# Kernel optimization log

Measured on AMD Instinct MI355X. Metric: run time of the kernel, lower is better.

Reference implementation:

```python
import jax
import jax.numpy as jnp
from jax import lax

D_MODEL = 1024
BATCH = 2
SEQ = 8192
DEPTH = 4
DEC_BATCH = 32
DEC_SEQ = 1
PAST_LEN = 8192

N_HEADS = 8
HEAD_DIM = 64
D_ATTN = N_HEADS * HEAD_DIM
D_POOL = D_MODEL - D_ATTN
POOL_WINDOWS = (2, 4, 8, 16)
N_POOL_GROUPS = len(POOL_WINDOWS)
POOL_GROUP_DIM = D_POOL // N_POOL_GROUPS
POOL_BUF = max(POOL_WINDOWS) - 1
DILATION_PATTERNS = ((128, 1), (512, 4), (2048, 16))
MAX_WINDOW = max(w for w, _ in DILATION_PATTERNS)
BLOCK = 128
D_IN = 3 * D_ATTN + D_POOL
D_FF = 4 * D_MODEL
D_PLE = 256
EPS = 1e-6
NEG_INF = -1e30
ATTN_SCALE = HEAD_DIM ** -0.5


def rmsnorm(x, g):
    xf = x.astype(jnp.float32)
    y = xf * lax.rsqrt(jnp.mean(xf * xf, axis=-1, keepdims=True) + EPS)
    return (y * g.astype(jnp.float32)).astype(x.dtype)


def _project(xn, w_in):
    B, T, _ = xn.shape
    proj = xn @ w_in
    q = proj[..., :D_ATTN].reshape(B, T, N_HEADS, HEAD_DIM)
    k = proj[..., D_ATTN:2 * D_ATTN].reshape(B, T, N_HEADS, HEAD_DIM)
    v = proj[..., 2 * D_ATTN:3 * D_ATTN].reshape(B, T, N_HEADS, HEAD_DIM)
    u = proj[..., 3 * D_ATTN:]
    return q, k, v, u


def _dilated_attn_prompt(q, k, v, window, dil):
    B, S, H, E = q.shape
    span = window // dil
    lc = -(-S // (dil * BLOCK)) * BLOCK
    nb = lc // BLOCK
    pad = lc * dil - S

    def to_classes(t):
        t = jnp.pad(t, ((0, 0), (0, pad), (0, 0), (0, 0)))
        t = t.reshape(B, lc, dil, H, E).transpose(0, 2, 3, 1, 4)
        return t.reshape(B, dil, H, nb, BLOCK, E)

    def with_prev(t):
        prev = jnp.pad(t, ((0, 0), (0, 0), (0, 0), (1, 0), (0, 0), (0, 0)))[:, :, :, :nb]
        return jnp.concatenate([prev, t], axis=4)

    qb = to_classes(q)
    kb = with_prev(to_classes(k))
    vb = with_prev(to_classes(v))
    s = jnp.einsum('bdhnqe,bdhnke->bdhnqk', qb, kb).astype(jnp.float32) * ATTN_SCALE
    qi = jnp.arange(BLOCK)[:, None]
    kj = jnp.arange(2 * BLOCK)[None, :] - BLOCK
    rel = qi - kj
    key_idx = jnp.arange(nb)[:, None, None] * BLOCK + kj[None]
    mask = (rel >= 0) & (rel <= span) & (key_idx >= 0)
    s = jnp.where(mask, s, NEG_INF)
    m = jnp.max(s, axis=-1, keepdims=True)
    p = jnp.exp(s - m)
    den = jnp.sum(p, axis=-1)
    o = jnp.einsum('bdhnqk,bdhnke->bdhnqe', p, vb.astype(jnp.float32)) / den[..., None]
    lse = m[..., 0] + jnp.log(den)
    o = o.reshape(B, dil, H, lc, E).transpose(0, 3, 1, 2, 4).reshape(B, lc * dil, H, E)[:, :S]
    lse = lse.reshape(B, dil, H, lc).transpose(0, 3, 1, 2).reshape(B, lc * dil, H)[:, :S]
    return o, lse


def _dilated_attn_sample(q, k_ext, v_ext, window, dil):
    T = q.shape[1]
    n_hist = k_ext.shape[1] - T
    span = window // dil
    idx = (n_hist + jnp.arange(T))[:, None] - dil * jnp.arange(span + 1)[None, :]
    valid = idx >= 0
    idx = jnp.maximum(idx, 0)
    kg = k_ext[:, idx]
    vg = v_ext[:, idx]
    s = jnp.einsum('bthe,btkhe->bthk', q, kg).astype(jnp.float32) * ATTN_SCALE
    s = jnp.where(valid[None, :, None, :], s, NEG_INF)
    m = jnp.max(s, axis=-1, keepdims=True)
    p = jnp.exp(s - m)
    den = jnp.sum(p, axis=-1)
    o = jnp.einsum('bthk,btkhe->bthe', p, vg.astype(jnp.float32)) / den[..., None]
    lse = m[..., 0] + jnp.log(den)
    return o, lse


def _pool_mix(u_ext, n_new, pool_w, pool_scale):
    B, R, _ = u_ext.shape
    uf = u_ext.astype(jnp.float32)
    cs = jnp.pad(jnp.cumsum(uf, axis=1), ((0, 0), (1, 0), (0, 0)))
    rows = jnp.arange(R - n_new, R)
    cur = uf[:, R - n_new:]
    groups = []
    for g, w in enumerate(POOL_WINDOWS):
        sl = slice(g * POOL_GROUP_DIM, (g + 1) * POOL_GROUP_DIM)
        lo = jnp.maximum(rows + 1 - w, 0)
        cnt = (rows + 1 - lo).astype(jnp.float32)
        mean = (cs[:, rows + 1, sl] - cs[:, lo, sl]) / cnt[None, :, None]
        groups.append(mean - cur[..., sl])
    z = jnp.stack(groups, axis=2)
    y = jnp.einsum('bngc,gcd->bngd', z, pool_w.astype(jnp.float32))
    y = y.reshape(B, n_new, D_POOL) * pool_scale.astype(jnp.float32)
    return y.astype(u_ext.dtype)


def _mixer_out(outs, lses, pooled, w_out):
    wts = jax.nn.softmax(jnp.stack(lses, axis=0), axis=0)
    attn = jnp.einsum('gbth,gbthe->bthe', wts, jnp.stack(outs, axis=0))
    B, T = attn.shape[:2]
    attn = attn.reshape(B, T, D_ATTN).astype(pooled.dtype)
    return jnp.concatenate([attn, pooled], axis=-1) @ w_out


def _mlp(h, g, w_up, w_down):
    a = jax.nn.relu(rmsnorm(h, g) @ w_up)
    return (a * a) @ w_down


def _ple(h, p, g, w_gate, w_ple):
    gate = jax.nn.sigmoid(rmsnorm(h, g) @ w_gate)
    return (p @ w_ple) * gate


def setup_inputs(seed: int = 0) -> dict:
    key = jax.random.key(seed)
    ks = jax.random.split(key, 20)
    nrm = jax.random.normal
    w_buf = min(MAX_WINDOW, PAST_LEN)
    return {
        'x_prompt': nrm(ks[0], (BATCH, SEQ, D_MODEL), jnp.float32),
        'x_sample': nrm(ks[1], (DEC_BATCH, DEC_SEQ, D_MODEL), jnp.float32),
        'cache_attn_kv': nrm(ks[2], (DEPTH, DEC_BATCH, w_buf, 2, N_HEADS, HEAD_DIM), jnp.float32),
        'state_pool': nrm(ks[3], (DEPTH, DEC_BATCH, POOL_BUF, D_POOL), jnp.float32),
        'p_prompt': nrm(ks[4], (DEPTH, BATCH, SEQ, D_PLE), jnp.float32),
        'p_sample': nrm(ks[5], (DEPTH, DEC_BATCH, DEC_SEQ, D_PLE), jnp.float32),
        'norm_attn_g': 1.0 + 0.05 * nrm(ks[6], (DEPTH, D_MODEL), jnp.float32),
        'w_in': nrm(ks[7], (DEPTH, D_MODEL, D_IN), jnp.float32) * D_MODEL ** -0.5,
        'pool_w': nrm(ks[8], (DEPTH, N_POOL_GROUPS, POOL_GROUP_DIM, POOL_GROUP_DIM), jnp.float32) * POOL_GROUP_DIM ** -0.5,
        'pool_scale': 1.0 + 0.1 * nrm(ks[9], (DEPTH, D_POOL), jnp.float32),
        'w_out': nrm(ks[10], (DEPTH, D_MODEL, D_MODEL), jnp.float32) * D_MODEL ** -0.5,
        'norm_mlp_g': 1.0 + 0.05 * nrm(ks[11], (DEPTH, D_MODEL), jnp.float32),
        'w_up': nrm(ks[12], (DEPTH, D_MODEL, D_FF), jnp.float32) * D_MODEL ** -0.5,
        'w_down': nrm(ks[13], (DEPTH, D_FF, D_MODEL), jnp.float32) * D_FF ** -0.5,
        'ple_norm_g': 1.0 + 0.05 * nrm(ks[14], (DEPTH, D_MODEL), jnp.float32),
        'w_ple_gate': nrm(ks[15], (DEPTH, D_MODEL, D_MODEL), jnp.float32) * D_MODEL ** -0.5,
        'w_ple': nrm(ks[16], (DEPTH, D_PLE, D_MODEL), jnp.float32) * D_PLE ** -0.5,
        'final_norm_g': 1.0 + 0.05 * nrm(ks[17], (D_MODEL,), jnp.float32),
    }


def reference(x_prompt, x_sample, cache_attn_kv, state_pool, p_prompt, p_sample,
              norm_attn_g, w_in, pool_w, pool_scale, w_out, norm_mlp_g, w_up, w_down,
              ple_norm_g, w_ple_gate, w_ple, final_norm_g):
    hp = x_prompt
    hs = x_sample
    S = x_prompt.shape[1]
    T = x_sample.shape[1]
    kv_keep = min(MAX_WINDOW, S)
    kv_p_list, kv_s_list, pool_p_list, pool_s_list = [], [], [], []
    for i in range(DEPTH):
        q, k, v, u = _project(rmsnorm(hp, norm_attn_g[i]), w_in[i])
        outs, lses = [], []
        for window, dil in DILATION_PATTERNS:
            o, l = _dilated_attn_prompt(q, k, v, window, dil)
            outs.append(o)
            lses.append(l)
        pooled = _pool_mix(u, S, pool_w[i], pool_scale[i])
        hp = hp + _mixer_out(outs, lses, pooled, w_out[i])
        hp = hp + _mlp(hp, norm_mlp_g[i], w_up[i], w_down[i])
        hp = hp + _ple(hp, p_prompt[i], ple_norm_g[i], w_ple_gate[i], w_ple[i])
        kv_p_list.append(jnp.stack([k, v], axis=2)[:, S - kv_keep:])
        pool_p_list.append(u[:, S - POOL_BUF:])

        q, k, v, u = _project(rmsnorm(hs, norm_attn_g[i]), w_in[i])
        kv_c = cache_attn_kv[i].astype(k.dtype)
        k_ext = jnp.concatenate([kv_c[:, :, 0], k], axis=1)
        v_ext = jnp.concatenate([kv_c[:, :, 1], v], axis=1)
        outs, lses = [], []
        for window, dil in DILATION_PATTERNS:
            o, l = _dilated_attn_sample(q, k_ext, v_ext, window, dil)
            outs.append(o)
            lses.append(l)
        u_ext = jnp.concatenate([state_pool[i].astype(u.dtype), u], axis=1)
        pooled = _pool_mix(u_ext, T, pool_w[i], pool_scale[i])
        hs = hs + _mixer_out(outs, lses, pooled, w_out[i])
        hs = hs + _mlp(hs, norm_mlp_g[i], w_up[i], w_down[i])
        hs = hs + _ple(hs, p_sample[i], ple_norm_g[i], w_ple_gate[i], w_ple[i])
        kv_s_list.append(jnp.stack([k, v], axis=2))
        pool_s_list.append(u_ext[:, -POOL_BUF:])

    y_prompt = rmsnorm(hp, final_norm_g)
    y_sample = rmsnorm(hs, final_norm_g)
    kv_prompt = jnp.stack(kv_p_list, axis=0)
    kv_sample = jnp.stack(kv_s_list, axis=0)
    pool_prompt = jnp.stack(pool_p_list, axis=0)
    pool_sample = jnp.stack(pool_s_list, axis=0)
    return (y_prompt, y_sample, kv_prompt, kv_sample, pool_prompt, pool_sample)
```

## Files before the change

### kernel.hip

```cpp
#include <hip/hip_runtime.h>
#include <cstdio>
#include <cstdint>
#ifndef MK_SPLIT
#define MK_SPLIT 0
#endif
constexpr int NWAVES = 8;

constexpr int NL = 4, NB = 2, SEQ = 8192, M = NB * SEQ, D = 1024, DIN = 2048, DFF = 4096, DPLE = 256, SB = 32, WBUF = 2048, PBUF = 15, DP = 512;
constexpr float QSCALE = 0.125f * 1.4426950408889634f;
constexpr int N_PHASES = 2 + 6 * NL;
constexpr size_t O_YP = 0, O_YS = (size_t)M * D, O_KVP = O_YS + (size_t)SB * D, O_KVS = O_KVP + (size_t)NL * NB * WBUF * 1024, O_PP = O_KVS + (size_t)NL * SB * 1024,
                 O_PS = O_PP + (size_t)NL * NB * PBUF * DP, O_END = O_PS + (size_t)NL * SB * PBUF * DP;
static_assert(O_END == 34762752, "d_out size");

constexpr size_t MiB = 1u << 20, KiB = 1u << 10;
constexpr size_t WS_CTL = 0, CTL_ZERO_BYTES = 1 * MiB;
constexpr size_t WS_W = 2 * MiB, W_LAYER = 25 * MiB;
constexpr size_t W_IN = 0, W_OUT = 4 * MiB, W_UP = 6 * MiB, W_DN = 14 * MiB, W_GT = 22 * MiB, W_PL = 24 * MiB;
constexpr size_t WS_HB0 = 104 * MiB, WS_HB1 = 136 * MiB;
constexpr size_t WS_H = 168 * MiB;
constexpr size_t WS_QKVU = 232 * MiB;
constexpr size_t WS_AO = 296 * MiB;
constexpr size_t WS_ACT = 328 * MiB;
constexpr size_t WS_PE = 456 * MiB;
// ... 109 lines not shown
        const bool kvt = (u.pn >= 2) && (u.pn < 6) && ((u.pm & 31) >= 24);
        const bool plt = (u.pn >= 6) && ((u.pm & 31) == 31);
#pragma unroll
        for (int ai = 0; ai < 2; ++ai)
#pragma unroll
            for (int m = 0; m < 4; ++m) { const int row = row0 + ai * HALF + m * 16, t = t0 + ai * HALF + m * 16;
                const float rs = row_rstd(ss, row);
#pragma unroll
                for (int bj = 0; bj < 2; ++bj) { const int col = col0 + bj * HALF;
                    const f32x4 v0 = acc[ai][bj][m][0] * rs, v1 = acc[ai][bj][m][1] * rs;
                    *(u32x4*)(O + (size_t)row * 2048 + col) = pack8(v0 * sc, v1 * sc);
                    if (kvt) { float* p = kv_out + ((size_t)(b * 2048 + (t - 6144)) * 1024 + (col - 512)); *(f32x4*)p = v0; *(f32x4*)(p + 4) = v1; }
                    if (plt && t >= 8177) { float* p = pool_out + ((size_t)(b * 15 + (t - 8177)) * 512 + (col - 1536)); *(f32x4*)p = v0; *(f32x4*)(p + 4) = v1; } } }
    }
};
struct EpiUp {
    static constexpr bool PERM = true, AFTER_DRAIN = false;
    int l;
    __device__ __forceinline__ void operator()(const f32x4 (&acc)[2][2][4][2], const Unit& u, int wr, int wc, int fr, int fq) const {
        asm volatile("" : "+v"(fr), "+v"(fq));
        unsigned char* ws = KWS();
        bf16_t* O = (bf16_t*)(ws + WS_ACT); const float* ss = (const float*)(ws + WS_SS) + (size_t)M * 4;
        const int row0 = u.pm * BM + wr * 64 + fr, col0 = u.pn * BM + wc * 32 + 8 * fq;
#pragma unroll
        for (int ai = 0; ai < 2; ++ai)
#pragma unroll
            for (int m = 0; m < 4; ++m) { const int row = row0 + ai * HALF + m * 16;
                const float rs = row_rstd(ss, row);
#pragma unroll
                for (int bj = 0; bj < 2; ++bj) {
                    f32x4 v0 = acc[ai][bj][m][0] * rs, v1 = acc[ai][bj][m][1] * rs;
#pragma unroll
                    for (int e = 0; e < 4; ++e) { const float a = fmaxf(v0[e], 0.f), c = fmaxf(v1[e], 0.f); v0[e] = a * a; v1[e] = c * c; }
                    *(u32x4*)(O + (size_t)row * 4096 + col0 + bj * HALF) = pack8(v0, v1); } }
    }
};
__device__ __forceinline__ void ss_finish(PG8_LAS unsigned char* lds, float* ssout, const Unit& u) {
    asm volatile("s_waitcnt lgkmcnt(0)" ::: "memory"); __builtin_amdgcn_s_barrier(); asm volatile("" ::: "memory");
    if (threadIdx.x < 256) { const f32x4 p = *(const PG8_LAS f32x4*)(lds + threadIdx.x * 16); ssout[(size_t)(u.pm * BM + threadIdx.x) * 4 + u.pn] = (p[0] + p[1]) + (p[2] + p[3]); }
}
struct EpiRes {
    static constexpr bool PERM = true, AFTER_DRAIN = true;
    int l, which;
    __device__ __forceinline__ void fused(f32x4 (&acc)[2][2][4][2], const Unit& u, int wr, int wc, int fr, int fq, PG8_LAS unsigned char* lds, int wid, int lane) const {
        asm volatile("" : "+v"(fr), "+v"(fq));
        unsigned char* ws = KWS();
        float* out = (float*)(ws + WS_H); const float* base = (which == 0 && l == 0) ? KIN(0) : (const float*)out;
        bf16_t* hb = (bf16_t*)(ws + ((l & 1) ? WS_HB1 : WS_HB0)); float* ssout = (float*)(ws + WS_SS) + (size_t)(1 + which) * M * 4;
        PG8_LAS float* P = (PG8_LAS float*)lds;
        const int row0 = u.pm * BM + wr * 64 + fr, col0 = u.pn * BM + wc * 32 + 8 * fq;
#pragma unroll
        for (int ai = 0; ai < 2; ++ai)
#pragma unroll
            for (int m = 0; m < 4; ++m) { const size_t off = (size_t)(row0 + ai * HALF + m * 16) * 1024 + col0; float q = 0.f;
#pragma unroll
                for (int bj = 0; bj < 2; ++bj) {
                    const f32x4 o0 = *(const f32x4*)(base + off + bj * HALF) + acc[ai][bj][m][0], o1 = *(const f32x4*)(base + off + bj * HALF + 4) + acc[ai][bj][m][1];
                    *(f32x4*)(out + off + bj * HALF) = o0; *(f32x4*)(out + off + bj * HALF + 4) = o1;
                    *(u32x4*)(hb + off + bj * HALF) = pack8(o0, o1);
                    q += dot4(o0) + dot4(o1); }
                q += __shfl_xor(q, 16); q += __shfl_xor(q, 32);
                if (fq == 0) P[(ai * HALF + wr * 64 + m * 16 + fr) * 4 + wc] = q;
                if (m & 1) asm volatile("" ::: "memory"); }
        ss_finish(lds, ssout, u);
    }
};
struct EpiGate {
    static constexpr bool PERM = true, AFTER_DRAIN = true;
    int l;
    __device__ __forceinline__ void fused(f32x4 (&acc)[2][2][4][2], const Unit& u, int wr, int wc, int fr, int fq, PG8_LAS unsigned char* lds, int wid, int lane) const {
        asm volatile("" : "+v"(fr), "+v"(fq));
        unsigned char* ws = KWS();
        float* out = (float*)(ws + WS_H); const float* base = out; bf16_t* hb = (bf16_t*)(ws + ((l & 1) ? WS_HB0 : WS_HB1)); const bf16_t* pe = (const bf16_t*)(ws + WS_PE);
        const float* ssin = (const float*)(ws + WS_SS) + (size_t)2 * M * 4; float* ssout = (float*)(ws + WS_SS);
        PG8_LAS float* P = (PG8_LAS float*)lds;
        const int row0 = u.pm * BM + wr * 64 + fr, col0 = u.pn * BM + wc * 32 + 8 * fq;
#pragma unroll
        for (int ai = 0; ai < 2; ++ai)
#pragma unroll
            for (int m = 0; m < 4; ++m) { const int row = row0 + ai * HALF + m * 16; const size_t off = (size_t)row * 1024 + col0; float q = 0.f;
                const float rs = row_rstd(ssin, row);
#pragma unroll
                for (int bj = 0; bj < 2; ++bj) {
                    f32x4 p0, p1; unpack8(*(const u32x4*)(pe + off + bj * HALF), p0, p1);
                    f32x4 g0 = acc[ai][bj][m][0] * (rs * -1.4426950408889634f), g1 = acc[ai][bj][m][1] * (rs * -1.4426950408889634f);
#pragma unroll
                    for (int e = 0; e < 4; ++e) { g0[e] = __builtin_amdgcn_rcpf(1.0f + __builtin_amdgcn_exp2f(g0[e])); g1[e] = __builtin_amdgcn_rcpf(1.0f + __builtin_amdgcn_exp2f(g1[e])); }
                    const f32x4 o0 = *(const f32x4*)(base + off + bj * HALF) + p0 * g0, o1 = *(const f32x4*)(base + off + bj * HALF + 4) + p1 * g1;
                    *(f32x4*)(out + off + bj * HALF) = o0; *(f32x4*)(out + off + bj * HALF + 4) = o1;
                    *(u32x4*)(hb + off + bj * HALF) = pack8(o0, o1);
                    q += dot4(o0) + dot4(o1); }
                q += __shfl_xor(q, 16); q += __shfl_xor(q, 32);
                if (fq == 0) P[(ai * HALF + wr * 64 + m * 16 + fr) * 4 + wc] = q;
                if (m & 1) asm volatile("" ::: "memory"); }
        ss_finish(lds, ssout, u);
    }
};

template <class Epi, class Sched, bool ALIGN_EPI = false, bool SP2 = false>
__device__ __forceinline__ void gemm_phase(PG8_LAS unsigned char* lds, const Gemm g, const Sched& S, const Epi& E, int wave_id) {
    int lane = (int)__builtin_amdgcn_mbcnt_hi(~0u, __builtin_amdgcn_mbcnt_lo(~0u, 0u)), widv = wave_id; asm volatile("" : "+v"(lane), "+v"(widv)); const int wid = __builtin_amdgcn_readfirstlane(widv);
    const int tid = wid * 64 + lane, wr = wid >> 2, wc = wid & 3, fr = lane & 15, fq = lane >> 4;
    const int K = g.K, nt = K / BK;
    unsigned voffA[2], voffB[2];
#pragma unroll
    for (int i = 0; i < 2; ++i) { int R, C; stage_rc(tid * 16 + i * 8192, R, C); const int Rb = Epi::PERM ? ((R & ~31) + perm32(R & 31)) : R;
        voffA[i] = (unsigned)(R * K + C) * 2u; voffB[i] = (unsigned)(Rb * K + C) * 2u; }
    const size_t kstep = (size_t)(BK * 2);
    const size_t hstep = (size_t)HALF * K * 2;
    const size_t tstep = 2 * hstep;
    const unsigned ldsw = (unsigned)wid * 1024u;
    const int aoff = lds_byte(wr * 64 + fr, fq * 8), boff = lds_byte(wc * 32 + fr, fq * 8);
#define PG8_SA(b, h) (((b) * 2 + (h)) * HTB)
#define PG8_SB(b, h) ((4 + (b) * 2 + (h)) * HTB)
#define PG8_STAGE(bufoff, gbase, voff) do { _Pragma("unroll") for (int _i = 0; _i < 2; ++_i) \
        __builtin_amdgcn_global_load_lds((const unsigned*)((const char*)(gbase) + (voff)[_i]), (PG8_LAS unsigned*)(lds + (bufoff) + ldsw + _i * 8192), 16, 0, 0); } while (0)
#define PG8_LDA(dst, b, h) do { _Pragma("unroll") for (int m = 0; m < 4; ++m) _Pragma("unroll") for (int k = 0; k < 2; ++k) dst[m][k] = *(const PG8_LAS bf16x8*)(lds + PG8_SA(b, h) + aoff + m * 2048 + k * 1024); } while (0)
#define PG8_LDB(dst, b, h) do { _Pragma("unroll") for (int n = 0; n < 2; ++n) _Pragma("unroll") for (int k = 0; k < 2; ++k) dst[n][k] = *(const PG8_LAS bf16x8*)(lds + PG8_SB(b, h) + boff + n * 2048 + k * 1024); } while (0)
#define PG8_MMA(ai, bj, At, Bt) do { __builtin_amdgcn_s_setprio(1); _Pragma("unroll") for (int m = 0; m < 4; ++m) _Pragma("unroll") for (int n = 0; n < 2; ++n) _Pragma("unroll") for (int k = 0; k < 2; ++k) \
        acc[ai][bj][m][n] = __builtin_amdgcn_mfma_f32_16x16x32_bf16(Bt[n][k], At[m][k], acc[ai][bj][m][n], 0, 0, 0); __builtin_amdgcn_s_setprio(0); } while (0)
#define PG8_WAIT_V(n) asm volatile("s_waitcnt vmcnt(" #n ")" ::: "memory")
#define PG8_WAIT_L(n) asm volatile("s_waitcnt lgkmcnt(" #n ")" ::: "memory")
#define PG8_BAR __builtin_amdgcn_s_barrier()
#define PG8_SCHED __builtin_amdgcn_sched_barrier(0)
    Unit cur, nxt; int ui = 0;
    if (!S.next(0, cur)) return;
    f32x4 acc[2][2][4][2];
// ... 188 lines not shown
        for (int i = 0; i < 32; ++i) { const f32x4 p = *(const LAS f32x4*)(scr + i * 128 + 4 * d4); acc[i] += (p[0] * v0 + p[1] * v1) + (p[2] * v2 + p[3] * v3); }
    }
    v4u* dst = (v4u*)(WT + (size_t)n * 1024 + 512 + kp0);
#pragma unroll
    for (int j = 0; j < 4; ++j) { v4u o; o.x = pk2(acc[8 * j], acc[8 * j + 1]); o.y = pk2(acc[8 * j + 2], acc[8 * j + 3]); o.z = pk2(acc[8 * j + 4], acc[8 * j + 5]); o.w = pk2(acc[8 * j + 6], acc[8 * j + 7]); dst[j] = o; }
    LDS_WAIT(); asm volatile("" ::: "memory");
}
__device__ __forceinline__ void xrow_item(const float* __restrict__ xrow, bf16* __restrict__ orow, float* __restrict__ ssrow, int nss, float* __restrict__ copy, int lane) {
    const f32x4* xr = (const f32x4*)xrow + lane;
    f32x4 v[4]; float s = 0.f;
#pragma unroll
    for (int j = 0; j < 4; ++j) { v[j] = xr[64 * j]; s += (v[j][0] * v[j][0] + v[j][1] * v[j][1]) + (v[j][2] * v[j][2] + v[j][3] * v[j][3]); }
    s = wave_sum(s);
    v2u* o8 = (v2u*)orow + lane;
#pragma unroll
    for (int j = 0; j < 4; ++j) { v2u o; o.x = pk2(v[j][0], v[j][1]); o.y = pk2(v[j][2], v[j][3]); o8[64 * j] = o; }
    if (copy) {
#pragma unroll
        for (int j = 0; j < 4; ++j) ((f32x4*)copy + lane)[64 * j] = v[j];
    }
    if (lane < nss) ssrow[lane] = (lane == 0) ? s : 0.f;
}
__device__ __forceinline__ void cvt_item(const float* __restrict__ src, bf16* __restrict__ dst, int item, int lane) {
    const size_t idx = (size_t)item * 512 + lane * 8;
    const f32x4 a = *(const f32x4*)(src + idx), b = *(const f32x4*)(src + idx + 4);
    v4u o; o.x = pk2(a[0], a[1]); o.y = pk2(a[2], a[3]); o.z = pk2(b[0], b[1]); o.w = pk2(b[2], b[3]);
    *(v4u*)(dst + idx) = o;
}
__device__ __forceinline__ void final_row(const float* __restrict__ hrow, float rstd, const float* __restrict__ gf, float* __restrict__ yrow, int lane) {
#pragma unroll
    for (int j = 0; j < 4; ++j) { const f32x4 v = ((const f32x4*)hrow + lane)[64 * j], gg = ((const f32x4*)gf + lane)[64 * j]; ((f32x4*)yrow + lane)[64 * j] = v * rstd * gg; }
}

__device__ __forceinline__ int crow(int i, int hi) { return (i & 3) + 8 * (i >> 2) + 4 * hi; }
__device__ __forceinline__ s16x4 vtr(LAS unsigned char* p) { typedef short v4i16_t __attribute__((ext_vector_type(4))); return __builtin_bit_cast(s16x4, __builtin_amdgcn_ds_read_tr16_b64_v4i16((LAS v4i16_t*)p)); }
__device__ __forceinline__ unsigned cvtpk(float lo, float hi) { typedef float f2 __attribute__((ext_vector_type(2))); typedef __bf16 b2 __attribute__((ext_vector_type(2))); f2 v = {lo, hi}; b2 b = __builtin_convertvector(v, b2); return __builtin_bit_cast(unsigned, b); }
__device__ __forceinline__ void attn_tile(const bf16* __restrict__ X  , int h, int dsh, int r, int c0, LAS unsigned char* vst  ,
                                          bf16* __restrict__ OP  , float* __restrict__ LS  , int lane) {
    const int r32 = lane & 31, hi = lane >> 5;
    const int nskip = (c0 < 128) ? ((128 - c0) >> 5) : 0;
    const float NEG = -1e30f;
    bf16x8 qf[4];
    { const bf16* qp = X + (size_t)(((c0 + r32) << dsh) + r) * 2048 + h * 64 + 8 * hi;
#pragma unroll
      for (int ds = 0; ds < 4; ++ds) qf[ds] = *(const bf16x8*)(qp + 16 * ds); }
    f32x16 s[5];
#pragma unroll
    for (int blk = 0; blk < 5; ++blk) {
        if (blk >= nskip) {
            const int kc = c0 - 128 + 32 * blk + r32;
            const bf16* kp = X + (size_t)((kc << dsh) + r) * 2048 + 512 + h * 64 + 8 * hi;
            f32x16 a;
#pragma unroll
            for (int i = 0; i < 16; ++i) a[i] = 0.f;
#pragma unroll
            for (int ds = 0; ds < 4; ++ds) a = __builtin_amdgcn_mfma_f32_32x32x16_bf16(*(const bf16x8*)(kp + 16 * ds), qf[ds], a, 0, 0, 0);
            s[blk] = a;
        } else {
#pragma unroll
            for (int i = 0; i < 16; ++i) s[blk][i] = NEG;
        }
    }
#pragma unroll
    for (int i = 0; i < 16; ++i) { const int kr = crow(i, hi); if (kr < r32) s[0][i] = NEG; if (kr > r32) s[4][i] = NEG; }
    float m = s[4][0];
#pragma unroll
// ... 148 lines not shown
    const bf16* bp = Bt + (size_t)(n0 + r16) * K + wave * KW + 8 * kq;
#pragma unroll 2
    for (int k = 0; k < KW; k += 32) {
        const bf16x8 a0 = *(const bf16x8*)(ap + k), a1 = *(const bf16x8*)(ap + (size_t)16 * K + k);
#pragma unroll
        for (int c = 0; c < 4; ++c) { const bf16x8 bb = *(const bf16x8*)(bp + (size_t)c * 16 * K + k);
            acc[0][c] = __builtin_amdgcn_mfma_f32_16x16x32_bf16(a0, bb, acc[0][c], 0, 0, 0); acc[1][c] = __builtin_amdgcn_mfma_f32_16x16x32_bf16(a1, bb, acc[1][c], 0, 0, 0); }
    }
#pragma unroll
    for (int a = 0; a < 2; ++a)
#pragma unroll
        for (int c = 0; c < 4; ++c)
#pragma unroll
            for (int i = 0; i < 4; ++i) red[(wave * 32 + 16 * a + 4 * kq + i) * 64 + 16 * c + r16] = acc[a][c][i];
    __syncthreads();
    const int row = tid >> 4, c4 = (tid & 15) * 4;
    f32x4 sum = (f32x4){0.f, 0.f, 0.f, 0.f};
#pragma unroll
    for (int w = 0; w < 8; ++w) sum += *(const LAS f32x4*)(red + (w * 32 + row) * 64 + c4);
    return sum;
}
__device__ __forceinline__ float srstd(const float* __restrict__ sss, int row) {
    const f32x4* p = (const f32x4*)(sss + row * 16); const f32x4 a = p[0] + p[1] + p[2] + p[3];
    return __builtin_amdgcn_rsqf(((a[0] + a[1]) + (a[2] + a[3])) * (1.0f / 1024.0f) + 1e-6f);
}
__device__ __forceinline__ void sss_put(float* __restrict__ sss, int row, int task, const f32x4 o, int tid) {
    float q = (o[0] * o[0] + o[1] * o[1]) + (o[2] * o[2] + o[3] * o[3]);
    q += __shfl_xor(q, 1); q += __shfl_xor(q, 2); q += __shfl_xor(q, 4); q += __shfl_xor(q, 8);
    if ((tid & 15) == 0) sss[row * 16 + task] = q;
}

struct Args { const float* in[18]; float* out; unsigned char* ws; int ph_lo, ph_hi; };
#define IN(k) (lo <= (k) && (k) < hi)
#define SEAM(k) do { if (IN((k) + 1)) { bar.bar = (unsigned*)(KWS() + WS_CTL) + CW_BAR; xcd_barrier(bar); } } while (0)
#define PH_TID() int lane = (int)__builtin_amdgcn_mbcnt_hi(~0u, __builtin_amdgcn_mbcnt_lo(~0u, 0u)); asm volatile("" : "+v"(lane)); const int tid = wave * 64 + lane;
template <int L> __device__ __forceinline__ void layer_phases(LAS unsigned char* lds, const int lo, const int hi, const int G, const int bx, const int wave, XcdBarrier& bar) {
    constexpr int l = L;
    LAS float* red0 = (LAS float*)(lds + RING_OFF); LAS float* red1 = (LAS float*)(lds + RING_OFF + 65536);
        const int pb = 1 + 6 * l;
        if (IN(pb + 0)) {
            PH_TID();
            if (bx < DIN / 64) {
                unsigned char* ws = KWS(); float* outp = KOUT();
                const bf16* hsbx = (const bf16*)(ws + WS_SMP + ((l & 1) ? SMP_HSB1 : SMP_HSB0));
                for (int t = bx; t < DIN / 64; t += G) {
                    const f32x4 v = sg_tile<D>(hsbx, (const bf16*)(ws + WS_W + l * W_LAYER + W_IN), t * 64, red0, wave, lane, tid) * srstd((const float*)(ws + WS_SMP + SMP_SSS), tid >> 4);
                    const int row = tid >> 4, col = t * 64 + (tid & 15) * 4;
                    if (col < 512) *(f32x4*)((float*)(ws + WS_SMP + SMP_QS) + row * 512 + col) = v * QSCALE;
                    else if (col < 1536) *(f32x4*)(outp + O_KVS + (size_t)l * SB * 1024 + row * 1024 + (col - 512)) = v;
                    else *(f32x4*)(outp + O_PS + (size_t)l * SB * PBUF * DP + (size_t)(row * 15 + 14) * 512 + (col - 1536)) = v;
                    __syncthreads();
                }
            }
            unsigned char* ws = KWS();
            pg8::Gemm g{(const bf16*)(ws + ((l & 1) ? WS_HB1 : WS_HB0)), (const bf16*)(ws + WS_W + l * W_LAYER + W_IN), M, DIN, D}; pg8::StaticOrder S; S.init(M, DIN, G, bx);
            pg8::EpiProj E{l};
            pg8::gemm_phase<pg8::EpiProj, pg8::StaticOrder, true, true>(lds + RING_OFF, g, S, E, wave);
            SEAM(pb + 0);
        }
        if (IN(pb + 1)) {
            PH_TID();
            { unsigned char* ws = KWS(); float* outp = KOUT();
              const float* cache_kv = KIN(2) + (size_t)l * SB * 2048 * 1024; const float* state_pool = KIN(3) + (size_t)l * SB * PBUF * DP;
              for (int su = bx; su < SB * 8; su += G)
                sample_attn_unit(cache_kv, state_pool, (const float*)(ws + WS_SMP + SMP_QS), outp + O_KVS + (size_t)l * SB * 1024, outp + O_PS + (size_t)l * SB * PBUF * DP, (bf16*)(ws + WS_SMP + SMP_AOS), su >> 3, su & 7, red0, wave, lane, tid); }
            { unsigned char* ws = KWS();
              const bf16* QKVU = (const bf16*)(ws + WS_QKVU); bf16* OPART = (bf16*)(ws + WS_OPART); float* LSE = (float*)(ws + WS_LSE);
              for (int uid = bx; uid < 256; uid += G) {
                const int h = uid & 7, bc = uid >> 3, b = bc >> 4, T0 = (bc & 15) * 512;
                const bf16* X = QKVU + (size_t)b * SEQ * 2048;
                LAS unsigned char* vst = lds + RING_OFF + 8192 + wave * 8192;
                for (int tile = wave; tile < 48; tile += 8) {
                    const int gp = tile >> 4, idx = tile & 15;
                    int dsh, r, c0;
                    if (gp == 0) { dsh = 0; r = 0; c0 = T0 + 32 * idx; }
                    else if (gp == 1) { dsh = 2; r = idx & 3; c0 = (T0 >> 2) + 32 * (idx >> 2); }
                    else { dsh = 4; r = idx; c0 = T0 >> 4; }
                    attn_tile(X, h, dsh, r, c0, vst, OPART + ((size_t)gp * M + (size_t)b * SEQ) * 512, LSE + ((size_t)gp * M + (size_t)b * SEQ) * 8, lane);
                }
                VM_WAIT(); __syncthreads();
                merge_z_unit(QKVU, OPART, LSE, (bf16*)(ws + WS_AO), b, h, T0, tid);
              } }
            SEAM(pb + 1);
        }
        if (IN(pb + 2)) {
            PH_TID();
            if (bx < D / 64) {
                unsigned char* ws = KWS();
                float* HS = (float*)(ws + WS_SMP + SMP_HS); bf16* hsbx = (bf16*)(ws + WS_SMP + ((l & 1) ? SMP_HSB1 : SMP_HSB0));
                for (int t = bx; t < D / 64; t += G) {
                    const f32x4 s = sg_tile<D>((const bf16*)(ws + WS_SMP + SMP_AOS), (const bf16*)(ws + WS_W + l * W_LAYER + W_OUT), t * 64, red0, wave, lane, tid);
                    const int row = tid >> 4, col = t * 64 + (tid & 15) * 4;
                    const f32x4 o = *(const f32x4*)(HS + row * D + col) + s;
                    *(f32x4*)(HS + row * D + col) = o; v2u w; w.x = pk2(o[0], o[1]); w.y = pk2(o[2], o[3]); *(v2u*)(hsbx + row * D + col) = w;
                    sss_put((float*)(ws + WS_SMP + SMP_SSS) + 512, row, t, o, tid);
                    __syncthreads();
                }
            }
            unsigned char* ws = KWS();
            pg8::Gemm g{(const bf16*)(ws + WS_AO), (const bf16*)(ws + WS_W + l * W_LAYER + W_OUT), M, D, D}; pg8::StaticOrder S; S.init(M, D, G, bx);
            pg8::EpiRes E{l, 0};
            pg8::gemm_phase<pg8::EpiRes, pg8::StaticOrder, false, true>(lds + RING_OFF, g, S, E, wave);
            SEAM(pb + 2);
        }
        if (IN(pb + 3)) {
            PH_TID();
            if (bx < DFF / 64) {
                unsigned char* ws = KWS();
                bf16* ACTS = (bf16*)(ws + WS_SMP + SMP_ACTS);
                for (int t = bx; t < DFF / 64; t += G) {
                    const f32x4 s = sg_tile<D>((const bf16*)(ws + WS_SMP + ((l & 1) ? SMP_HSB1 : SMP_HSB0)), (const bf16*)(ws + WS_W + l * W_LAYER + W_UP), t * 64, red0, wave, lane, tid) * srstd((const float*)(ws + WS_SMP + SMP_SSS) + 512, tid >> 4);
                    const int row = tid >> 4, col = t * 64 + (tid & 15) * 4;
                    const float a0 = fmaxf(s[0], 0.f), a1 = fmaxf(s[1], 0.f), a2 = fmaxf(s[2], 0.f), a3 = fmaxf(s[3], 0.f);
                    v2u w; w.x = pk2(a0 * a0, a1 * a1); w.y = pk2(a2 * a2, a3 * a3); *(v2u*)(ACTS + row * DFF + col) = w;
                    __syncthreads();
                }
            }
            unsigned char* ws = KWS();
            pg8::Gemm g{(const bf16*)(ws + ((l & 1) ? WS_HB1 : WS_HB0)), (const bf16*)(ws + WS_W + l * W_LAYER + W_UP), M, DFF, D}; pg8::StaticOrder S; S.init(M, DFF, G, bx);
            pg8::EpiUp E{l};
            pg8::gemm_phase<pg8::EpiUp, pg8::StaticOrder, true, true>(lds + RING_OFF, g, S, E, wave);
            SEAM(pb + 3);
        }
        if (IN(pb + 4)) {
            PH_TID();
            if (bx < D / 64) {
                unsigned char* ws = KWS();
                float* HS = (float*)(ws + WS_SMP + SMP_HS); bf16* hsbx = (bf16*)(ws + WS_SMP + ((l & 1) ? SMP_HSB1 : SMP_HSB0));
                for (int t = bx; t < D / 64; t += G) {
                    const f32x4 s = sg_tile<DFF>((const bf16*)(ws + WS_SMP + SMP_ACTS), (const bf16*)(ws + WS_W + l * W_LAYER + W_DN), t * 64, red0, wave, lane, tid);
                    const int row = tid >> 4, col = t * 64 + (tid & 15) * 4;
                    const f32x4 o = *(const f32x4*)(HS + row * D + col) + s;
                    *(f32x4*)(HS + row * D + col) = o; v2u w; w.x = pk2(o[0], o[1]); w.y = pk2(o[2], o[3]); *(v2u*)(hsbx + row * D + col) = w;
                    sss_put((float*)(ws + WS_SMP + SMP_SSS) + 1024, row, t, o, tid);
                    __syncthreads();
                }
            }
            unsigned char* ws = KWS();
            pg8::Gemm g{(const bf16*)(ws + WS_ACT), (const bf16*)(ws + WS_W + l * W_LAYER + W_DN), M, D, DFF}; pg8::StaticOrder S; S.init(M, D, G, bx);
            pg8::EpiRes E{l, 1};
            pg8::gemm_phase<pg8::EpiRes, pg8::StaticOrder, false, true>(lds + RING_OFF, g, S, E, wave);
            SEAM(pb + 4);
        }
        if (IN(pb + 5)) {
            PH_TID();
            if (bx < D / 64) {
                unsigned char* ws = KWS();
                float* HS = (float*)(ws + WS_SMP + SMP_HS); bf16* hsby = (bf16*)(ws + WS_SMP + ((l & 1) ? SMP_HSB0 : SMP_HSB1));
                for (int t = bx; t < D / 64; t += G) {
                    const f32x4 gt = sg_tile<D>((const bf16*)(ws + WS_SMP + ((l & 1) ? SMP_HSB1 : SMP_HSB0)), (const bf16*)(ws + WS_W + l * W_LAYER + W_GT), t * 64, red0, wave, lane, tid) * (srstd((const float*)(ws + WS_SMP + SMP_SSS) + 1024, tid >> 4) * -1.4426950408889634f);
                    const f32x4 pe = sg_tile<DPLE>((const bf16*)(ws + WS_SMP + SMP_PSB) + (size_t)l * SB * DPLE, (const bf16*)(ws + WS_W + l * W_LAYER + W_PL), t * 64, red1, wave, lane, tid);
                    const int row = tid >> 4, col = t * 64 + (tid & 15) * 4;
                    f32x4 o = *(const f32x4*)(HS + row * D + col);
#pragma unroll
                    for (int e = 0; e < 4; ++e) o[e] += pe[e] * __builtin_amdgcn_rcpf(1.0f + __builtin_amdgcn_exp2f(gt[e]));
                    *(f32x4*)(HS + row * D + col) = o; v2u w; w.x = pk2(o[0], o[1]); w.y = pk2(o[2], o[3]); *(v2u*)(hsby + row * D + col) = w;
                    sss_put((float*)(ws + WS_SMP + SMP_SSS), row, t, o, tid);
                    __syncthreads();
                }
            }
            { unsigned char* ws = KWS();
              pg8::Gemm g{(const bf16*)(ws + WS_PB) + (size_t)l * M * DPLE, (const bf16*)(ws + WS_W + l * W_LAYER + W_PL), M, D, DPLE}; pg8::StaticOrder S; S.init(M, D, G, bx);
              pg8::EpiPlain E{D};
              pg8::gemm_phase<pg8::EpiPlain, pg8::StaticOrder, false, true>(lds + RING_OFF, g, S, E, wave); }
            { unsigned char* ws = KWS();
              pg8::Gemm g{(const bf16*)(ws + ((l & 1) ? WS_HB1 : WS_HB0)), (const bf16*)(ws + WS_W + l * W_LAYER + W_GT), M, D, D}; pg8::StaticOrder S; S.init(M, D, G, bx);
              pg8::EpiGate E{l};
              pg8::gemm_phase<pg8::EpiGate, pg8::StaticOrder, false, true>(lds + RING_OFF, g, S, E, wave); }
            SEAM(pb + 5);
        }
}
__global__ void __launch_bounds__(NWAVES * 64, 2) fwd(Args args) {
    extern __shared__ __attribute__((aligned(16))) unsigned char lds_raw[];
    LAS unsigned char* lds = (LAS unsigned char*)lds_raw;
    volatile LAS unsigned* MISC = (volatile LAS unsigned*)(lds + MISC_OFF);
    const int tid0 = threadIdx.x, wave = __builtin_amdgcn_readfirstlane(tid0 >> 6);
    const int G = gridDim.x, bx = blockIdx.x;
    for (int u = tid0; u < (LDS_BYTES - LDSCTL_OFF) / 4; u += NWAVES * 64) ((LAS unsigned*)(lds + LDSCTL_OFF))[u] = 0u;
    __syncthreads();
    const int lo = args.ph_lo, hi = args.ph_hi;
    XcdBarrier bar; bar.bar = nullptr; bar.x = 0; bar.st = MISC + 8;
    if (hi - lo > 1) bar = xcd_barrier_post((unsigned*)(KWS() + WS_CTL) + CW_BAR, MISC + 8);
    LAS float* red0 = (LAS float*)(lds + RING_OFF); LAS float* red1 = (LAS float*)(lds + RING_OFF + 65536);

    if (IN(0)) {
            PH_TID();
        const int vcu = (G % 8 == 0) ? (bx % 8) * (G / 8) + bx / 8 : bx;
        const int gw = vcu * NWAVES + wave, NGW = G * NWAVES;
        unsigned char* ws = KWS();
        LAS float* scr = (LAS float*)(lds + RING_OFF + wave * 16384);
        constexpr int I_FOLD = 256, I_IN = 512, I_OUT = 128, I_UP = 1024, I_DN = 1024, I_GT = 256, I_PL = 64, I_REST = I_IN + I_OUT + I_UP + I_DN + I_GT + I_PL;
        { const float* pool_w = KIN(8); const float* pool_scale = KIN(9); const float* w_out = KIN(10);
          for (int it = gw; it < NL * I_FOLD; it += NGW) { const int l = it / I_FOLD, r = it % I_FOLD;
            fold_item(pool_w + (size_t)l * 4 * 128 * 128, pool_scale + l * 512, w_out + (size_t)l * 1024 * 1024, (bf16*)(ws + WS_W + l * W_LAYER + W_OUT), scr, r, lane); } }
        for (int it = gw; it < NL * I_REST; it += NGW) { const int l = it / I_REST; int r = it % I_REST;
            unsigned char* wl = ws + WS_W + l * W_LAYER;
            const float* W; int N; const float* g; bf16* WT; int ldk;
            if (r < I_IN) { W = KIN(7) + (size_t)l * 1024 * 2048; N = 2048; g = KIN(6) + l * 1024; WT = (bf16*)(wl + W_IN); ldk = 1024; }
            else if ((r -= I_IN) < I_OUT) { W = KIN(10) + (size_t)l * 1024 * 1024; N = 1024; g = nullptr; WT = (bf16*)(wl + W_OUT); ldk = 1024; }
            else if ((r -= I_OUT) < I_UP) { W = KIN(12) + (size_t)l * 1024 * 4096; N = 4096; g = KIN(11) + l * 1024; WT = (bf16*)(wl + W_UP); ldk = 1024; }
            else if ((r -= I_UP) < I_DN) { W = KIN(13) + (size_t)l * 4096 * 1024; N = 1024; g = nullptr; WT = (bf16*)(wl + W_DN); ldk = 4096; }
            else if ((r -= I_DN) < I_GT) { W = KIN(15) + (size_t)l * 1024 * 1024; N = 1024; g = KIN(14) + l * 1024; WT = (bf16*)(wl + W_GT); ldk = 1024; }
            else { r -= I_GT; W = KIN(16) + (size_t)l * 256 * 1024; N = 1024; g = nullptr; WT = (bf16*)(wl + W_PL); ldk = 256; }
            tr_item(W, N, g, WT, ldk, r, lane); }
        { const float* x_prompt = KIN(0); bf16* HB0 = (bf16*)(ws + WS_HB0); float* SS_A = (float*)(ws + WS_SS);
          for (int m = gw; m < M; m += NGW) xrow_item(x_prompt + (size_t)m * D, HB0 + (size_t)m * D, SS_A + (size_t)m * 4, 4, nullptr, lane); }
        { const float* p_prompt = KIN(4); bf16* PB = (bf16*)(ws + WS_PB);
          for (int it = gw; it < NL * M * DPLE / 512; it += NGW) cvt_item(p_prompt, PB, it, lane); }
        { const float* x_sample = KIN(1); unsigned char* smp = ws + WS_SMP;
          for (int m = gw; m < SB; m += NGW) xrow_item(x_sample + (size_t)m * D, (bf16*)(smp + SMP_HSB0) + (size_t)m * D, (float*)(smp + SMP_SSS) + m * 16, 16, (float*)(smp + SMP_HS) + (size_t)m * D, lane);
          const float* p_sample = KIN(5);
          for (int it = gw; it < NL * SB * DPLE / 512; it += NGW) cvt_item(p_sample, (bf16*)(smp + SMP_PSB), it, lane); }
        VM_WAIT(); __syncthreads();
        SEAM(0);
    }

    layer_phases<0>(lds, lo, hi, G, bx, wave, bar);
    layer_phases<1>(lds, lo, hi, G, bx, wave, bar);
    layer_phases<2>(lds, lo, hi, G, bx, wave, bar);
    layer_phases<3>(lds, lo, hi, G, bx, wave, bar);
    if (IN(N_PHASES - 1)) {
            PH_TID();
        const int gw = bx * NWAVES + wave, NGW = G * NWAVES;
        unsigned char* ws = KWS(); float* outp = KOUT(); const float* g_final = KIN(17);
        const float* H = (const float*)(ws + WS_H); const float* SS_A = (const float*)(ws + WS_SS);
        for (int m = gw; m < M; m += NGW) final_row(H + (size_t)m * D, pg8::row_rstd(SS_A, m), g_final, outp + O_YP + (size_t)m * D, lane);
        for (int m = gw; m < SB; m += NGW) final_row((const float*)(ws + WS_SMP + SMP_HS) + (size_t)m * D, srstd((const float*)(ws + WS_SMP + SMP_SSS), m), g_final, outp + O_YS + (size_t)m * D, lane);
    }
#undef IN
#undef SEAM
}

extern "C" void kernel_launch(void* const* d_in, const int* in_sizes, int n_in, void* d_out, int out_size, void* d_ws, size_t ws_size, hipStream_t stream) {
    static int grid = 0;
    if (grid == 0) {
        if (n_in != 18 || in_sizes[0] != M * D || (size_t)out_size != O_END || ws_size < WS_END) { fprintf(stderr, "kernel_launch: unexpected shapes (n_in %d, in0 %d, out %d, ws %zu); nothing launched\n", n_in, n_in > 0 ? in_sizes[0] : -1, out_size, ws_size); grid = -1; return; }
        int dev = 0, cus = 0, per_cu = 0;
        if (hipGetDevice(&dev) != hipSuccess || hipDeviceGetAttribute(&cus, hipDeviceAttributeMultiprocessorCount, dev) != hipSuccess) { fprintf(stderr, "kernel_launch: device query failed\n"); grid = -1; return; }
        if (hipFuncSetAttribute((const void*)fwd, hipFuncAttributeMaxDynamicSharedMemorySize, LDS_BYTES) != hipSuccess) { fprintf(stderr, "kernel_launch: hipFuncSetAttribute failed\n"); grid = -1; return; }
        if (hipOccupancyMaxActiveBlocksPerMultiprocessor(&per_cu, (const void*)fwd, NWAVES * 64, LDS_BYTES) != hipSuccess || per_cu < 1) fprintf(stderr, "kernel_launch: note: occupancy query reports %d workgroups per CU\n", per_cu);
        (void)hipGetLastError();
        grid = cus;
        if (grid != 256) fprintf(stderr, "kernel_launch: %d CUs: this kernel is built for a 256-CU device\n", grid);
    }
    if (grid < 0) return;
    if (hipMemsetAsync((char*)d_ws + WS_CTL, 0, CTL_ZERO_BYTES, stream) != hipSuccess) { fprintf(stderr, "kernel_launch: memset failed\n"); return; }
    Args a{};
    for (int i = 0; i < 18; ++i) a.in[i] = (const float*)d_in[i];
    a.out = (float*)d_out; a.ws = (unsigned char*)d_ws;
#if MK_SPLIT
    for (int p = 0; p < N_PHASES; ++p) { a.ph_lo = p; a.ph_hi = p + 1; hipLaunchKernelGGL(fwd, dim3(grid), dim3(NWAVES * 64), LDS_BYTES, stream, a); }
#else
    a.ph_lo = 0; a.ph_hi = N_PHASES;
    hipLaunchKernelGGL(fwd, dim3(grid), dim3(NWAVES * 64), LDS_BYTES, stream, a);
#endif
    const hipError_t le = hipPeekAtLastError();
    if (le != hipSuccess) fprintf(stderr, "kernel_launch: launch failed: %s\n", hipGetErrorName(le));
}
```

Measured before the change: 2.694 ms.

## Keep the residual stream in bf16 only and drop the fp32 hidden buffer

The residual-add epilogues (attention out-proj, MLP down-proj, PLE gate) now read the running hidden state from the bf16 ping-pong buffer and write only bf16 back. The fp32 H buffer is no longer read or written. The final RMSNorm reads from the bf16 buffer. This cuts fp32 global read/write traffic in three epilogues per layer, at the cost of rounding the residual to bf16 after every add, which can accumulate error across layers. Compile-time repetition macros (all defaulting to 1) and a dummy output redirect are also added, as profiling scaffolding.

```diff
diff --git a/kernel.hip b/kernel.hip
--- a/kernel.hip
+++ b/kernel.hip
@@ -165,7 +165,13 @@
                     f32x4 v0 = acc[ai][bj][m][0] * rs, v1 = acc[ai][bj][m][1] * rs;
 #pragma unroll
                     for (int e = 0; e < 4; ++e) { const float a = fmaxf(v0[e], 0.f), c = fmaxf(v1[e], 0.f); v0[e] = a * a; v1[e] = c * c; }
-                    *(u32x4*)(O + (size_t)row * 4096 + col0 + bj * HALF) = pack8(v0, v1); } }
+                    const u32x4 pk = pack8(v0, v1);
+#ifdef REP_EPI4
+                    for (int rep = 0; rep < REP_EPI4; ++rep) { asm volatile("" ::: "memory"); *(u32x4*)(O + (size_t)row * 4096 + col0 + bj * HALF) = pk; }
+#else
+                    *(u32x4*)(O + (size_t)row * 4096 + col0 + bj * HALF) = pk;
+#endif
+                    } }
     }
 };
 __device__ __forceinline__ void ss_finish(PG8_LAS unsigned char* lds, float* ssout, const Unit& u) {
@@ -174,12 +180,12 @@
 }
 struct EpiRes {
     static constexpr bool PERM = true, AFTER_DRAIN = true;
-    int l, which;
+    int l, which, dummy;
     __device__ __forceinline__ void fused(f32x4 (&acc)[2][2][4][2], const Unit& u, int wr, int wc, int fr, int fq, PG8_LAS unsigned char* lds, int wid, int lane) const {
         asm volatile("" : "+v"(fr), "+v"(fq));
         unsigned char* ws = KWS();
-        float* out = (float*)(ws + WS_H); const float* base = (which == 0 && l == 0) ? KIN(0) : (const float*)out;
-        bf16_t* hb = (bf16_t*)(ws + ((l & 1) ? WS_HB1 : WS_HB0)); float* ssout = (float*)(ws + WS_SS) + (size_t)(1 + which) * M * 4;
+        const bf16_t* base = (const bf16_t*)(ws + ((l & 1) ? WS_HB1 : WS_HB0)); bf16_t* hb = dummy ? (bf16_t*)(ws + WS_H) : (bf16_t*)(ws + ((l & 1) ? WS_HB1 : WS_HB0));
+        float* ssout = (float*)(ws + WS_SS) + (size_t)(1 + which) * M * 4;
         PG8_LAS float* P = (PG8_LAS float*)lds;
         const int row0 = u.pm * BM + wr * 64 + fr, col0 = u.pn * BM + wc * 32 + 8 * fq;
 #pragma unroll
@@ -188,23 +194,22 @@
             for (int m = 0; m < 4; ++m) { const size_t off = (size_t)(row0 + ai * HALF + m * 16) * 1024 + col0; float q = 0.f;
 #pragma unroll
                 for (int bj = 0; bj < 2; ++bj) {
-                    const f32x4 o0 = *(const f32x4*)(base + off + bj * HALF) + acc[ai][bj][m][0], o1 = *(const f32x4*)(base + off + bj * HALF + 4) + acc[ai][bj][m][1];
-                    *(f32x4*)(out + off + bj * HALF) = o0; *(f32x4*)(out + off + bj * HALF + 4) = o1;
+                    f32x4 b0, b1; unpack8(*(const u32x4*)(base + off + bj * HALF), b0, b1);
+                    const f32x4 o0 = b0 + acc[ai][bj][m][0], o1 = b1 + acc[ai][bj][m][1];
                     *(u32x4*)(hb + off + bj * HALF) = pack8(o0, o1);
                     q += dot4(o0) + dot4(o1); }
                 q += __shfl_xor(q, 16); q += __shfl_xor(q, 32);
-                if (fq == 0) P[(ai * HALF + wr * 64 + m * 16 + fr) * 4 + wc] = q;
-                if (m & 1) asm volatile("" ::: "memory"); }
+                if (fq == 0) P[(ai * HALF + wr * 64 + m * 16 + fr) * 4 + wc] = q; }
         ss_finish(lds, ssout, u);
     }
 };
 struct EpiGate {
     static constexpr bool PERM = true, AFTER_DRAIN = true;
-    int l;
+    int l, dummy;
     __device__ __forceinline__ void fused(f32x4 (&acc)[2][2][4][2], const Unit& u, int wr, int wc, int fr, int fq, PG8_LAS unsigned char* lds, int wid, int lane) const {
         asm volatile("" : "+v"(fr), "+v"(fq));
         unsigned char* ws = KWS();
-        float* out = (float*)(ws + WS_H); const float* base = out; bf16_t* hb = (bf16_t*)(ws + ((l & 1) ? WS_HB0 : WS_HB1)); const bf16_t* pe = (const bf16_t*)(ws + WS_PE);
+        const bf16_t* base = (const bf16_t*)(ws + ((l & 1) ? WS_HB1 : WS_HB0)); bf16_t* hb = dummy ? (bf16_t*)(ws + WS_H) : (bf16_t*)(ws + ((l & 1) ? WS_HB0 : WS_HB1)); const bf16_t* pe = (const bf16_t*)(ws + WS_PE);
         const float* ssin = (const float*)(ws + WS_SS) + (size_t)2 * M * 4; float* ssout = (float*)(ws + WS_SS);
         PG8_LAS float* P = (PG8_LAS float*)lds;
         const int row0 = u.pm * BM + wr * 64 + fr, col0 = u.pn * BM + wc * 32 + 8 * fq;
@@ -215,17 +220,15 @@
                 const float rs = row_rstd(ssin, row);
 #pragma unroll
                 for (int bj = 0; bj < 2; ++bj) {
-                    f32x4 p0, p1; unpack8(*(const u32x4*)(pe + off + bj * HALF), p0, p1);
+                    f32x4 p0, p1, b0, b1; unpack8(*(const u32x4*)(pe + off + bj * HALF), p0, p1); unpack8(*(const u32x4*)(base + off + bj * HALF), b0, b1);
                     f32x4 g0 = acc[ai][bj][m][0] * (rs * -1.4426950408889634f), g1 = acc[ai][bj][m][1] * (rs * -1.4426950408889634f);
 #pragma unroll
                     for (int e = 0; e < 4; ++e) { g0[e] = __builtin_amdgcn_rcpf(1.0f + __builtin_amdgcn_exp2f(g0[e])); g1[e] = __builtin_amdgcn_rcpf(1.0f + __builtin_amdgcn_exp2f(g1[e])); }
-                    const f32x4 o0 = *(const f32x4*)(base + off + bj * HALF) + p0 * g0, o1 = *(const f32x4*)(base + off + bj * HALF + 4) + p1 * g1;
-                    *(f32x4*)(out + off + bj * HALF) = o0; *(f32x4*)(out + off + bj * HALF + 4) = o1;
+                    const f32x4 o0 = b0 + p0 * g0, o1 = b1 + p1 * g1;
                     *(u32x4*)(hb + off + bj * HALF) = pack8(o0, o1);
                     q += dot4(o0) + dot4(o1); }
                 q += __shfl_xor(q, 16); q += __shfl_xor(q, 32);
-                if (fq == 0) P[(ai * HALF + wr * 64 + m * 16 + fr) * 4 + wc] = q;
-                if (m & 1) asm volatile("" ::: "memory"); }
+                if (fq == 0) P[(ai * HALF + wr * 64 + m * 16 + fr) * 4 + wc] = q; }
         ss_finish(lds, ssout, u);
     }
 };
@@ -480,6 +483,13 @@
     for (int j = 0; j < 4; ++j) { const f32x4 v = ((const f32x4*)hrow + lane)[64 * j], gg = ((const f32x4*)gf + lane)[64 * j]; ((f32x4*)yrow + lane)[64 * j] = v * rstd * gg; }
 }
 
+__device__ __forceinline__ void final_row_bf(const bf16* __restrict__ hrow, float rstd, const float* __restrict__ gf, float* __restrict__ yrow, int lane) {
+#pragma unroll
+    for (int j = 0; j < 2; ++j) { const v4u x = ((const v4u*)hrow + lane)[64 * j]; const f32x4 g0 = ((const f32x4*)gf)[(64 * j + lane) * 2], g1 = ((const f32x4*)gf)[(64 * j + lane) * 2 + 1];
+        f32x4 a = {bflo(x.x), bfhi(x.x), bflo(x.y), bfhi(x.y)}, b = {bflo(x.z), bfhi(x.z), bflo(x.w), bfhi(x.w)};
+        ((f32x4*)yrow)[(64 * j + lane) * 2] = a * rstd * g0; ((f32x4*)yrow)[(64 * j + lane) * 2 + 1] = b * rstd * g1; }
+}
+
 __device__ __forceinline__ int crow(int i, int hi) { return (i & 3) + 8 * (i >> 2) + 4 * hi; }
 __device__ __forceinline__ s16x4 vtr(LAS unsigned char* p) { typedef short v4i16_t __attribute__((ext_vector_type(4))); return __builtin_bit_cast(s16x4, __builtin_amdgcn_ds_read_tr16_b64_v4i16((LAS v4i16_t*)p)); }
 __device__ __forceinline__ unsigned cvtpk(float lo, float hi) { typedef float f2 __attribute__((ext_vector_type(2))); typedef __bf16 b2 __attribute__((ext_vector_type(2))); f2 v = {lo, hi}; b2 b = __builtin_convertvector(v, b2); return __builtin_bit_cast(unsigned, b); }
@@ -694,6 +704,39 @@
 
 struct Args { const float* in[18]; float* out; unsigned char* ws; int ph_lo, ph_hi; };
 #define IN(k) (lo <= (k) && (k) < hi)
+#ifndef REP_P0
+#define REP_P0 1
+#endif
+#ifndef REP_P1
+#define REP_P1 1
+#endif
+#ifndef REP_P2
+#define REP_P2 1
+#endif
+#ifndef REP_P2S
+#define REP_P2S 1
+#endif
+#ifndef REP_P4
+#define REP_P4 1
+#endif
+#ifndef REP_P3
+#define REP_P3 1
+#endif
+#ifndef REP_P5
+#define REP_P5 1
+#endif
+#ifndef REP_P6
+#define REP_P6 1
+#endif
+#ifndef REP_PE
+#define REP_PE 1
+#endif
+#ifndef REP_S1
+#define REP_S1 1
+#endif
+#ifndef REP_S4
+#define REP_S4 1
+#endif
 #define SEAM(k) do { if (IN((k) + 1)) { bar.bar = (unsigned*)(KWS() + WS_CTL) + CW_BAR; xcd_barrier(bar); } } while (0)
 #define PH_TID() int lane = (int)__builtin_amdgcn_mbcnt_hi(~0u, __builtin_amdgcn_mbcnt_lo(~0u, 0u)); asm volatile("" : "+v"(lane)); const int tid = wave * 64 + lane;
 template <int L> __device__ __forceinline__ void layer_phases(LAS unsigned char* lds, const int lo, const int hi, const int G, const int bx, const int wave, XcdBarrier& bar) {
@@ -702,6 +745,7 @@
         const int pb = 1 + 6 * l;
         if (IN(pb + 0)) {
             PH_TID();
+            for (int rep = 0; rep < REP_S1; ++rep)
             if (bx < DIN / 64) {
                 unsigned char* ws = KWS(); float* outp = KOUT();
                 const bf16* hsbx = (const bf16*)(ws + WS_SMP + ((l & 1) ? SMP_HSB1 : SMP_HSB0));
@@ -717,6 +761,7 @@
             unsigned char* ws = KWS();
             pg8::Gemm g{(const bf16*)(ws + ((l & 1) ? WS_HB1 : WS_HB0)), (const bf16*)(ws + WS_W + l * W_LAYER + W_IN), M, DIN, D}; pg8::StaticOrder S; S.init(M, DIN, G, bx);
             pg8::EpiProj E{l};
+            for (int rep = 0; rep < REP_P1; ++rep)
             pg8::gemm_phase<pg8::EpiProj, pg8::StaticOrder, true, true>(lds + RING_OFF, g, S, E, wave);
             SEAM(pb + 0);
         }
@@ -724,10 +769,12 @@
             PH_TID();
             { unsigned char* ws = KWS(); float* outp = KOUT();
               const float* cache_kv = KIN(2) + (size_t)l * SB * 2048 * 1024; const float* state_pool = KIN(3) + (size_t)l * SB * PBUF * DP;
+              for (int rep = 0; rep < REP_P2S; ++rep)
               for (int su = bx; su < SB * 8; su += G)
                 sample_attn_unit(cache_kv, state_pool, (const float*)(ws + WS_SMP + SMP_QS), outp + O_KVS + (size_t)l * SB * 1024, outp + O_PS + (size_t)l * SB * PBUF * DP, (bf16*)(ws + WS_SMP + SMP_AOS), su >> 3, su & 7, red0, wave, lane, tid); }
             { unsigned char* ws = KWS();
               const bf16* QKVU = (const bf16*)(ws + WS_QKVU); bf16* OPART = (bf16*)(ws + WS_OPART); float* LSE = (float*)(ws + WS_LSE);
+              for (int rep = 0; rep < REP_P2; ++rep)
               for (int uid = bx; uid < 256; uid += G) {
                 const int h = uid & 7, bc = uid >> 3, b = bc >> 4, T0 = (bc & 15) * 512;
                 const bf16* X = QKVU + (size_t)b * SEQ * 2048;
@@ -761,12 +808,14 @@
             }
             unsigned char* ws = KWS();
             pg8::Gemm g{(const bf16*)(ws + WS_AO), (const bf16*)(ws + WS_W + l * W_LAYER + W_OUT), M, D, D}; pg8::StaticOrder S; S.init(M, D, G, bx);
-            pg8::EpiRes E{l, 0};
-            pg8::gemm_phase<pg8::EpiRes, pg8::StaticOrder, false, true>(lds + RING_OFF, g, S, E, wave);
+            for (int rep = 0; rep < REP_P3; ++rep) {
+            pg8::EpiRes E{l, 0, rep < REP_P3 - 1};
+            pg8::gemm_phase<pg8::EpiRes, pg8::StaticOrder, false, true>(lds + RING_OFF, g, S, E, wave); }
             SEAM(pb + 2);
         }
         if (IN(pb + 3)) {
             PH_TID();
+            for (int rep = 0; rep < REP_S4; ++rep)
             if (bx < DFF / 64) {
                 unsigned char* ws = KWS();
                 bf16* ACTS = (bf16*)(ws + WS_SMP + SMP_ACTS);
@@ -781,6 +830,7 @@
             unsigned char* ws = KWS();
             pg8::Gemm g{(const bf16*)(ws + ((l & 1) ? WS_HB1 : WS_HB0)), (const bf16*)(ws + WS_W + l * W_LAYER + W_UP), M, DFF, D}; pg8::StaticOrder S; S.init(M, DFF, G, bx);
             pg8::EpiUp E{l};
+            for (int rep = 0; rep < REP_P4; ++rep)
             pg8::gemm_phase<pg8::EpiUp, pg8::StaticOrder, true, true>(lds + RING_OFF, g, S, E, wave);
             SEAM(pb + 3);
         }
@@ -800,8 +850,9 @@
             }
             unsigned char* ws = KWS();
             pg8::Gemm g{(const bf16*)(ws + WS_ACT), (const bf16*)(ws + WS_W + l * W_LAYER + W_DN), M, D, DFF}; pg8::StaticOrder S; S.init(M, D, G, bx);
-            pg8::EpiRes E{l, 1};
-            pg8::gemm_phase<pg8::EpiRes, pg8::StaticOrder, false, true>(lds + RING_OFF, g, S, E, wave);
+            for (int rep = 0; rep < REP_P5; ++rep) {
+            pg8::EpiRes E{l, 1, rep < REP_P5 - 1};
+            pg8::gemm_phase<pg8::EpiRes, pg8::StaticOrder, false, true>(lds + RING_OFF, g, S, E, wave); }
             SEAM(pb + 4);
         }
         if (IN(pb + 5)) {
@@ -824,11 +875,13 @@
             { unsigned char* ws = KWS();
               pg8::Gemm g{(const bf16*)(ws + WS_PB) + (size_t)l * M * DPLE, (const bf16*)(ws + WS_W + l * W_LAYER + W_PL), M, D, DPLE}; pg8::StaticOrder S; S.init(M, D, G, bx);
               pg8::EpiPlain E{D};
+              for (int rep = 0; rep < REP_PE; ++rep)
               pg8::gemm_phase<pg8::EpiPlain, pg8::StaticOrder, false, true>(lds + RING_OFF, g, S, E, wave); }
             { unsigned char* ws = KWS();
               pg8::Gemm g{(const bf16*)(ws + ((l & 1) ? WS_HB1 : WS_HB0)), (const bf16*)(ws + WS_W + l * W_LAYER + W_GT), M, D, D}; pg8::StaticOrder S; S.init(M, D, G, bx);
-              pg8::EpiGate E{l};
-              pg8::gemm_phase<pg8::EpiGate, pg8::StaticOrder, false, true>(lds + RING_OFF, g, S, E, wave); }
+              for (int rep = 0; rep < REP_P6; ++rep) {
+              pg8::EpiGate E{l, rep < REP_P6 - 1};
+              pg8::gemm_phase<pg8::EpiGate, pg8::StaticOrder, false, true>(lds + RING_OFF, g, S, E, wave); } }
             SEAM(pb + 5);
         }
 }
@@ -847,6 +900,7 @@
 
     if (IN(0)) {
             PH_TID();
+        for (int rep = 0; rep < REP_P0; ++rep) {
         const int vcu = (G % 8 == 0) ? (bx % 8) * (G / 8) + bx / 8 : bx;
         const int gw = vcu * NWAVES + wave, NGW = G * NWAVES;
         unsigned char* ws = KWS();
@@ -873,6 +927,7 @@
           for (int m = gw; m < SB; m += NGW) xrow_item(x_sample + (size_t)m * D, (bf16*)(smp + SMP_HSB0) + (size_t)m * D, (float*)(smp + SMP_SSS) + m * 16, 16, (float*)(smp + SMP_HS) + (size_t)m * D, lane);
           const float* p_sample = KIN(5);
           for (int it = gw; it < NL * SB * DPLE / 512; it += NGW) cvt_item(p_sample, (bf16*)(smp + SMP_PSB), it, lane); }
+        }
         VM_WAIT(); __syncthreads();
         SEAM(0);
     }
@@ -885,8 +940,8 @@
             PH_TID();
         const int gw = bx * NWAVES + wave, NGW = G * NWAVES;
         unsigned char* ws = KWS(); float* outp = KOUT(); const float* g_final = KIN(17);
-        const float* H = (const float*)(ws + WS_H); const float* SS_A = (const float*)(ws + WS_SS);
-        for (int m = gw; m < M; m += NGW) final_row(H + (size_t)m * D, pg8::row_rstd(SS_A, m), g_final, outp + O_YP + (size_t)m * D, lane);
+        const bf16* HBF = (const bf16*)(ws + ((NL & 1) ? WS_HB1 : WS_HB0)); const float* SS_A = (const float*)(ws + WS_SS);
+        for (int m = gw; m < M; m += NGW) final_row_bf(HBF + (size_t)m * D, pg8::row_rstd(SS_A, m), g_final, outp + O_YP + (size_t)m * D, lane);
         for (int m = gw; m < SB; m += NGW) final_row((const float*)(ws + WS_SMP + SMP_HS) + (size_t)m * D, srstd((const float*)(ws + WS_SMP + SMP_SSS), m), g_final, outp + O_YS + (size_t)m * D, lane);
     }
 #undef IN
```

Result: faster. 2.395 ms (-11.1%).
